# Optimization experiments

Measured on AMD Instinct MI355X. Metric: run time of the kernel, lower is better.

## Reference

```python
import jax, jax.numpy as jnp
from jax import lax

D_MODEL = 1024
BATCH = 8
SEQ = 2048
DEPTH = 2
DEC_BATCH = 32
DEC_SEQ = 64
PAST_LEN = 2048

CHUNK = 64
N_MIXERS = 2
N_GLA_LAYERS = (DEPTH + 1) // 2
N_FOX_LAYERS = DEPTH // 2

GLA_HEADS = 4
GLA_DK = D_MODEL // 2 // GLA_HEADS
GLA_DV = D_MODEL // GLA_HEADS
GLA_HK = GLA_HEADS * GLA_DK
GLA_HV = GLA_HEADS * GLA_DV
GLA_GATE_RANK = 16
GLA_GATE_TAU = 16.0
GLA_IN = 2 * GLA_HK + 2 * GLA_HV + GLA_GATE_RANK

FOX_HEADS = 16
FOX_HD = D_MODEL // FOX_HEADS
FOX_HW = FOX_HEADS * FOX_HD
FOX_IN = 3 * FOX_HW + FOX_HEADS
FOX_QBLOCK = 128
FOX_FORGET_BIAS_INIT = 3.0

D_FF = -(-8 * D_MODEL // (3 * 256)) * 256
EPS = 1e-6
MASK_VALUE = -1e30


def rmsnorm(x, g):
    xf = x.astype(jnp.float32)
    y = xf * lax.rsqrt(jnp.mean(xf * xf, axis=-1, keepdims=True) + EPS)
    return (y * g.astype(jnp.float32)).astype(x.dtype)


def swiglu(h, w_in, w_down):
    gu = h @ w_in
    gate, up = jnp.split(gu, [D_FF], axis=-1)
    return (jax.nn.silu(gate) * up) @ w_down


def gla_recurrence(q, k, v, g, s0):
    B, T = q.shape[:2]
    n = -(-T // CHUNK)
    pad = n * CHUNK - T

    def pad_t(a):
        return jnp.pad(a, ((0, 0), (0, pad), (0, 0), (0, 0)))

    def to_blocks(a):
        return a.reshape(B, n, CHUNK, a.shape[2], a.shape[3]).transpose(1, 0, 3, 2, 4)

    qc = to_blocks(pad_t(q)).astype(jnp.float32)
    kc = to_blocks(pad_t(k)).astype(jnp.float32)
    vc = to_blocks(pad_t(v)).astype(jnp.float32)
    gc = to_blocks(pad_t(g)).astype(jnp.float32)
    b = jnp.cumsum(gc, axis=3)
    b_last = b[:, :, :, -1:, :]
    qe = qc * jnp.exp(b) * (GLA_DK ** -0.5)
    ke = kc * jnp.exp(-b)
    kd = kc * jnp.exp(b_last - b)
    causal = jnp.tril(jnp.ones((CHUNK, CHUNK), dtype=bool))
    a = jnp.where(causal, jnp.einsum('nbhtd,nbhsd->nbhts', qe, ke), 0.0)
    o_intra = jnp.einsum('nbhts,nbhsv->nbhtv', a, vc)

    def step(s, xs):
        qe_c, kd_c, v_c, dec_c = xs
        o = jnp.einsum('bhtd,bhdv->bhtv', qe_c, s)
        s = s * dec_c[..., None] + jnp.einsum('bhsd,bhsv->bhdv', kd_c, v_c)
        return s, o

    s_fin, o_inter = lax.scan(step, s0.astype(jnp.float32),
                              (qe, kd, vc, jnp.exp(b_last[:, :, :, 0, :])))
    o = (o_intra + o_inter).transpose(1, 0, 3, 2, 4).reshape(B, n * CHUNK, GLA_HEADS, GLA_DV)[:, :T]
    return o.astype(q.dtype), s_fin.astype(s0.dtype)


def gla_mixer(h, s0, w_in, w_g2, b_g, norm_g, w_out):
    B, T, _ = h.shape
    proj = h @ w_in
    q, k, v, r, gl = jnp.split(proj, [GLA_HK, 2 * GLA_HK, 2 * GLA_HK + GLA_HV, 2 * GLA_HK + 2 * GLA_HV], axis=-1)
    q = q.reshape(B, T, GLA_HEADS, GLA_DK)
    k = k.reshape(B, T, GLA_HEADS, GLA_DK)
    v = v.reshape(B, T, GLA_HEADS, GLA_DV)
    g = (jax.nn.log_sigmoid((gl @ w_g2 + b_g).astype(jnp.float32)) / GLA_GATE_TAU)
    g = g.reshape(B, T, GLA_HEADS, GLA_DK)
    o, s = gla_recurrence(q, k, v, g, s0)
    o = rmsnorm(o, norm_g.reshape(GLA_HEADS, GLA_DV)).reshape(B, T, GLA_HV)
    return (o * jax.nn.silu(r)) @ w_out, s


def fox_attend(q, k, v, c_q, c_k, q_pos, k_pos):
    s = jnp.einsum('bqhd,bkhd->bhqk', q, k).astype(jnp.float32) * (FOX_HD ** -0.5)
    bias = c_q.transpose(0, 2, 1)[:, :, :, None] - c_k.transpose(0, 2, 1)[:, :, None, :]
    mask = k_pos[None, :] <= q_pos[:, None]
    p = jax.nn.softmax(jnp.where(mask, s + bias, MASK_VALUE), axis=-1)
    return jnp.einsum('bhqk,bkhd->bqhd', p.astype(v.dtype), v)


def fox_project(h, w_in, b_f):
    B, T, _ = h.shape
    proj = h @ w_in
    q, k, v, fl = jnp.split(proj, [FOX_HW, 2 * FOX_HW, 3 * FOX_HW], axis=-1)
    q = q.reshape(B, T, FOX_HEADS, FOX_HD)
    k = k.reshape(B, T, FOX_HEADS, FOX_HD)
    v = v.reshape(B, T, FOX_HEADS, FOX_HD)
    logf = jax.nn.log_sigmoid((fl + b_f).astype(jnp.float32))
    return q, k, v, logf


def fox_mixer_prompt(h, w_in, b_f, w_out):
    B, T, _ = h.shape
    q, k, v, logf = fox_project(h, w_in, b_f)
    c = jnp.cumsum(logf, axis=1)
    nb = T // FOX_QBLOCK
    qb = q.reshape(B, nb, FOX_QBLOCK, FOX_HEADS, FOX_HD).transpose(1, 0, 2, 3, 4)
    cb = c.reshape(B, nb, FOX_QBLOCK, FOX_HEADS).transpose(1, 0, 2, 3)
    pos = jnp.arange(T, dtype=jnp.int32)
    pb = pos.reshape(nb, FOX_QBLOCK)
    o = lax.map(lambda xs: fox_attend(xs[0], k, v, xs[1], c, xs[2], pos), (qb, cb, pb))
    o = o.transpose(1, 0, 2, 3, 4).reshape(B, T, FOX_HW)
    return o @ w_out, k, v, logf.astype(h.dtype)


def fox_mixer_sample(h, k_cache, v_cache, logf_cache, w_in, b_f, w_out):
    B, S, _ = h.shape
    P = k_cache.shape[1]
    q, k, v, logf = fox_project(h, w_in, b_f)
    k_all = jnp.concatenate([k_cache.astype(k.dtype), k], axis=1)
    v_all = jnp.concatenate([v_cache.astype(v.dtype), v], axis=1)
    c = jnp.cumsum(jnp.concatenate([logf_cache.astype(jnp.float32), logf], axis=1), axis=1)
    k_pos = jnp.arange(P + S, dtype=jnp.int32)
    q_pos = P + jnp.arange(S, dtype=jnp.int32)
    o = fox_attend(q, k_all, v_all, c[:, P:], c, q_pos, k_pos).reshape(B, S, FOX_HW)
    return o @ w_out, k, v, logf.astype(h.dtype)


def setup_inputs(seed: int = 0) -> dict:
    key = jax.random.key(seed)
    ks = jax.random.split(key, 24)
    nrm = lambda k, shape, scale: jax.random.normal(k, shape, jnp.float32) * scale
    return {
        "x_prompt": nrm(ks[0], (BATCH, SEQ, D_MODEL), 1.0),
        "x_sample": nrm(ks[1], (DEC_BATCH, DEC_SEQ, D_MODEL), 1.0),
        "state_gla": nrm(ks[2], (N_GLA_LAYERS, DEC_BATCH, GLA_HEADS, GLA_DK, GLA_DV), 0.5),
        "cache_fox_k": nrm(ks[3], (N_FOX_LAYERS, DEC_BATCH, PAST_LEN, FOX_HEADS, FOX_HD), 1.0),
        "cache_fox_v": nrm(ks[4], (N_FOX_LAYERS, DEC_BATCH, PAST_LEN, FOX_HEADS, FOX_HD), 1.0),
        "cache_fox_logf": jax.nn.log_sigmoid(FOX_FORGET_BIAS_INIT + nrm(ks[5], (N_FOX_LAYERS, DEC_BATCH, PAST_LEN, FOX_HEADS), 1.0)),
        "norm_mix": 1.0 + nrm(ks[6], (DEPTH, D_MODEL), 0.02),
        "gla_w_in": nrm(ks[7], (N_GLA_LAYERS, D_MODEL, GLA_IN), D_MODEL ** -0.5),
        "gla_w_g2": nrm(ks[8], (N_GLA_LAYERS, GLA_GATE_RANK, GLA_HK), GLA_GATE_RANK ** -0.5),
        "gla_b_g": nrm(ks[9], (N_GLA_LAYERS, GLA_HK), 0.1),
        "gla_norm": 1.0 + nrm(ks[10], (N_GLA_LAYERS, GLA_HV), 0.02),
        "gla_w_out": nrm(ks[11], (N_GLA_LAYERS, GLA_HV, D_MODEL), GLA_HV ** -0.5),
        "fox_w_in": nrm(ks[12], (N_FOX_LAYERS, D_MODEL, FOX_IN), D_MODEL ** -0.5),
        "fox_b_f": FOX_FORGET_BIAS_INIT + nrm(ks[13], (N_FOX_LAYERS, FOX_HEADS), 0.1),
        "fox_w_out": nrm(ks[14], (N_FOX_LAYERS, FOX_HW, D_MODEL), FOX_HW ** -0.5),
        "norm_ffn": 1.0 + nrm(ks[15], (DEPTH, D_MODEL), 0.02),
        "ffn_w_in": nrm(ks[16], (DEPTH, D_MODEL, 2 * D_FF), D_MODEL ** -0.5),
        "ffn_w_down": nrm(ks[17], (DEPTH, D_FF, D_MODEL), D_FF ** -0.5),
        "norm_final": 1.0 + nrm(ks[18], (D_MODEL,), 0.02),
    }


def reference(x_prompt, x_sample, state_gla, cache_fox_k, cache_fox_v, cache_fox_logf,
              norm_mix, gla_w_in, gla_w_g2, gla_b_g, gla_norm, gla_w_out,
              fox_w_in, fox_b_f, fox_w_out, norm_ffn, ffn_w_in, ffn_w_down, norm_final):
    xp, xs = x_prompt, x_sample
    gla_sp, gla_ss = [], []
    fox_kp, fox_vp, fox_fp, fox_ks, fox_vs, fox_fs = [], [], [], [], [], []
    for i in range(DEPTH):
        j = i // N_MIXERS
        hp = rmsnorm(xp, norm_mix[i])
        hs = rmsnorm(xs, norm_mix[i])
        if i % N_MIXERS == 0:
            s0 = jnp.zeros((xp.shape[0], GLA_HEADS, GLA_DK, GLA_DV), xp.dtype)
            op, sp = gla_mixer(hp, s0, gla_w_in[j], gla_w_g2[j], gla_b_g[j], gla_norm[j], gla_w_out[j])
            os_, ss = gla_mixer(hs, state_gla[j], gla_w_in[j], gla_w_g2[j], gla_b_g[j], gla_norm[j], gla_w_out[j])
            gla_sp.append(sp)
            gla_ss.append(ss)
        else:
            op, kp, vp, fp = fox_mixer_prompt(hp, fox_w_in[j], fox_b_f[j], fox_w_out[j])
            os_, ks_, vs_, fs_ = fox_mixer_sample(hs, cache_fox_k[j], cache_fox_v[j], cache_fox_logf[j],
                                                 fox_w_in[j], fox_b_f[j], fox_w_out[j])
            fox_kp.append(kp); fox_vp.append(vp); fox_fp.append(fp)
            fox_ks.append(ks_); fox_vs.append(vs_); fox_fs.append(fs_)
        xp = xp + op
        xs = xs + os_
        xp = xp + swiglu(rmsnorm(xp, norm_ffn[i]), ffn_w_in[i], ffn_w_down[i])
        xs = xs + swiglu(rmsnorm(xs, norm_ffn[i]), ffn_w_in[i], ffn_w_down[i])
    y_prompt = rmsnorm(xp, norm_final)
    y_sample = rmsnorm(xs, norm_final)
    gla_state_p = jnp.stack(gla_sp, axis=0)
    gla_state_s = jnp.stack(gla_ss, axis=0)
    fox_k_p = jnp.stack(fox_kp, axis=0)
    fox_v_p = jnp.stack(fox_vp, axis=0)
    fox_logf_p = jnp.stack(fox_fp, axis=0)
    fox_k_s = jnp.stack(fox_ks, axis=0)
    fox_v_s = jnp.stack(fox_vs, axis=0)
    fox_logf_s = jnp.stack(fox_fs, axis=0)
    return (y_prompt, y_sample, gla_state_p, fox_k_p, fox_v_p, fox_logf_p,
            gla_state_s, fox_k_s, fox_v_s, fox_logf_s)
```

## Files before the change

kernel.hip:

```cpp
#include <hip/hip_runtime.h>
#include <hip/hip_cooperative_groups.h>
#include <cstdio>
#include <cstdint>
#include <cmath>
namespace cg = cooperative_groups;
#define MK_MULTI 0
namespace pg8 {
#define PG8_LAS __attribute__((address_space(3)))
typedef unsigned short bf16_t;
typedef short bf16x8 __attribute__((ext_vector_type(8)));
typedef float f32x4 __attribute__((ext_vector_type(4)));
typedef unsigned u32x4 __attribute__((ext_vector_type(4)));
constexpr int BM = 256, BK = 64, HALF = 128, HTB = HALF * BK * 2  , STAGE_BYTES = 8 * HTB, NXCD = 8, WGM = 8;

__host__ __device__ __forceinline__ int lds_byte(int r, int c) { const int st = (r >> 4) * 2 + (c >> 5), rr = r & 15, cc = c & 31, ob = rr * 64 + cc * 2; return st * 1024 + (ob ^ (((ob >> 9) & 1) << 5)); }
__host__ __device__ __forceinline__ void stage_rc(int b, int& R, int& C) { const int st = b / 1024, sb = b % 1024, swz = sb ^ (((sb >> 9) & 1) << 5); R = (st >> 1) * 16 + swz / 64; C = (st & 1) * 32 + (swz % 64) / 2; }
__host__ __device__ __forceinline__ int perm32(int rho) { const int n = rho >> 4, i = rho & 15; return 8 * (i >> 2) + 4 * n + (i & 3); }

struct Unit { int pm, pn; };
struct Gemm { const bf16_t* A; const bf16_t* Bt; int M, N, K; };

struct StaticOrder {
    int nM, nN, nwg, G, c;
    __host__ __device__ void init(int M, int N, int G_, int c_) { nM = M / BM; nN = N / BM; nwg = nM * nN; G = G_; c = c_; }
    __host__ __device__ bool next(int i, Unit& u) const {
        const long L = (long)i * G + c; if (L >= nwg) return false;
        int wgid = (int)L; { const int q = nwg / NXCD, r = nwg % NXCD, xcd = wgid % NXCD, off = wgid / NXCD; wgid = (xcd < r ? xcd * (q + 1) : r * (q + 1) + (xcd - r) * q) + off; }
        const int nig = WGM * nN, gid = wgid / nig, fm = gid * WGM, gsz = (nM - fm) < WGM ? (nM - fm) : WGM;
        u.pm = fm + ((wgid % nig) % gsz); u.pn = (wgid % nig) / gsz; return true;
    }
    __device__ __forceinline__ void a_ready(const Unit&) const {}
    __device__ __forceinline__ void done(const Unit&) const {}
};

__device__ __forceinline__ unsigned cvt_pk_bf16(float lo, float hi) { unsigned r; asm volatile("v_cvt_pk_bf16_f32 %0, %1, %2" : "=v"(r) : "v"(lo), "v"(hi)); return r; }
template <class Epi, class Sched, bool ALIGN_EPI = false, bool SP2 = false>
__device__ __forceinline__ void gemm_phase(PG8_LAS unsigned char* lds, const Gemm g, const Sched& S, const Epi& E) {
    const int tid = threadIdx.x, wid = __builtin_amdgcn_readfirstlane(tid >> 6), lane = tid & 63, wr = wid >> 2, wc = wid & 3, fr = lane & 15, fq = lane >> 4;
    const int K = g.K, nt = K / BK;
    unsigned voffA[2], voffB[2];
#pragma unroll
    for (int i = 0; i < 2; ++i) { int R, C; stage_rc(tid * 16 + i * 8192, R, C); const int Rb = Epi::PERM ? ((R & ~31) + perm32(R & 31)) : R;
        voffA[i] = (unsigned)(R * K + C) * 2u; voffB[i] = (unsigned)(Rb * K + C) * 2u; }
    const size_t kstep = (size_t)(BK * 2);
    const size_t hstep = (size_t)HALF * K * 2;
    const size_t tstep = 2 * hstep;
    const unsigned ldsw = (unsigned)wid * 1024u;
    const int aoff = lds_byte(wr * 64 + fr, fq * 8), boff = lds_byte(wc * 32 + fr, fq * 8);
#define PG8_SA(b, h) (((b) * 2 + (h)) * HTB)
#define PG8_SB(b, h) ((4 + (b) * 2 + (h)) * HTB)
#define PG8_STAGE(bufoff, gbase, voff) do { _Pragma("unroll") for (int _i = 0; _i < 2; ++_i) \
        __builtin_amdgcn_global_load_lds((const unsigned*)((const char*)(gbase) + (voff)[_i]), (PG8_LAS unsigned*)(lds + (bufoff) + ldsw + _i * 8192), 16, 0, 0); } while (0)
#define PG8_LDA(dst, b, h) do { _Pragma("unroll") for (int m = 0; m < 4; ++m) _Pragma("unroll") for (int k = 0; k < 2; ++k) dst[m][k] = *(const PG8_LAS bf16x8*)(lds + PG8_SA(b, h) + aoff + m * 2048 + k * 1024); } while (0)
#define PG8_LDB(dst, b, h) do { _Pragma("unroll") for (int n = 0; n < 2; ++n) _Pragma("unroll") for (int k = 0; k < 2; ++k) dst[n][k] = *(const PG8_LAS bf16x8*)(lds + PG8_SB(b, h) + boff + n * 2048 + k * 1024); } while (0)
#define PG8_MMA(ai, bj, At, Bt) do { __builtin_amdgcn_s_setprio(1); _Pragma("unroll") for (int m = 0; m < 4; ++m) _Pragma("unroll") for (int n = 0; n < 2; ++n) _Pragma("unroll") for (int k = 0; k < 2; ++k) \
        acc[ai][bj][m][n] = __builtin_amdgcn_mfma_f32_16x16x32_bf16(Bt[n][k], At[m][k], acc[ai][bj][m][n], 0, 0, 0); __builtin_amdgcn_s_setprio(0); } while (0)
#define PG8_WAIT_V(n) asm volatile("s_waitcnt vmcnt(" #n ")" ::: "memory")
#define PG8_WAIT_L(n) asm volatile("s_waitcnt lgkmcnt(" #n ")" ::: "memory")
#define PG8_BAR __builtin_amdgcn_s_barrier()
#define PG8_SCHED __builtin_amdgcn_sched_barrier(0)
    Unit cur, nxt; int ui = 0;
    if (!S.next(0, cur)) return;
    f32x4 acc[2][2][4][2];
#pragma unroll
    for (int a = 0; a < 2; ++a)
#pragma unroll
        for (int b = 0; b < 2; ++b)
#pragma unroll
            for (int m = 0; m < 4; ++m)
#pragma unroll
                for (int n = 0; n < 2; ++n) acc[a][b][m][n] = (f32x4){0.f, 0.f, 0.f, 0.f};
    bf16x8 At[4][2], B0[2][2], B1[2][2];
    const char* cA = (const char*)g.A + (size_t)cur.pm * tstep; const char* cB = (const char*)g.Bt + (size_t)cur.pn * tstep;
    S.a_ready(cur);
    if constexpr (SP2) {
        PG8_STAGE(PG8_SB(0, 0), cB, voffB); PG8_STAGE(PG8_SB(0, 1), cB + hstep, voffB); PG8_STAGE(PG8_SA(0, 0), cA, voffA); PG8_STAGE(PG8_SA(0, 1), cA + hstep, voffA);
        if (wr == 1) PG8_BAR;
        PG8_WAIT_V(2); PG8_BAR;
        PG8_STAGE(PG8_SB(1, 0), cB + kstep, voffB); PG8_STAGE(PG8_SA(1, 0), cA + kstep, voffA); PG8_STAGE(PG8_SB(1, 1), cB + hstep + kstep, voffB);
        PG8_WAIT_V(6); PG8_BAR;
    } else {
        PG8_STAGE(PG8_SB(0, 0), cB, voffB); PG8_STAGE(PG8_SA(0, 0), cA, voffA); PG8_STAGE(PG8_SB(0, 1), cB + hstep, voffB); PG8_STAGE(PG8_SA(0, 1), cA + hstep, voffA);
        if (wr == 1) PG8_BAR;
        PG8_WAIT_V(4); PG8_BAR;
        PG8_STAGE(PG8_SB(1, 0), cB + kstep, voffB); PG8_STAGE(PG8_SA(1, 0), cA + kstep, voffA); PG8_STAGE(PG8_SB(1, 1), cB + hstep + kstep, voffB);
        PG8_WAIT_V(6); PG8_BAR;
    }
    for (;;) {
        const bool has_next = S.next(ui + 1, nxt);
        const char* nA = has_next ? (const char*)g.A + (size_t)nxt.pm * tstep : cA; const char* nB = has_next ? (const char*)g.Bt + (size_t)nxt.pn * tstep : cB;
        for (int t = 0; t < nt; t += 2) {
            const bool last = (t == nt - 2);
            const char* a1 = cA + (size_t)(t + 1) * kstep;
            const char* a2 = last ? nA : cA + (size_t)(t + 2) * kstep; const char* b2 = last ? nB : cB + (size_t)(t + 2) * kstep;
            const char* a3 = a2 + kstep; const char* b3 = b2 + kstep;
            if (last && has_next) S.a_ready(nxt);
            if constexpr (SP2) {
            PG8_LDB(B0, 0, 0); PG8_LDB(B1, 0, 1); PG8_SCHED; PG8_LDA(At, 0, 0); PG8_STAGE(PG8_SA(1, 1), a1 + hstep, voffA);
            PG8_WAIT_V(8); PG8_WAIT_L(0); PG8_BAR; PG8_MMA(0, 0, At, B0); PG8_MMA(0, 1, At, B1); PG8_BAR; PG8_SCHED;
            PG8_LDA(At, 0, 1); PG8_STAGE(PG8_SB(0, 0), b2, voffB); PG8_STAGE(PG8_SB(0, 1), b2 + hstep, voffB); PG8_STAGE(PG8_SA(0, 0), a2, voffA);
            PG8_WAIT_V(8); PG8_WAIT_L(0); PG8_BAR; PG8_MMA(1, 0, At, B0); PG8_MMA(1, 1, At, B1); PG8_BAR; PG8_SCHED;
            PG8_LDB(B0, 1, 0); PG8_LDB(B1, 1, 1); PG8_SCHED; PG8_LDA(At, 1, 0); PG8_STAGE(PG8_SA(0, 1), a2 + hstep, voffA);
            PG8_WAIT_V(8); PG8_WAIT_L(0); PG8_BAR; PG8_MMA(0, 0, At, B0); PG8_MMA(0, 1, At, B1); PG8_BAR; PG8_SCHED;
            PG8_LDA(At, 1, 1); PG8_STAGE(PG8_SB(1, 0), b3, voffB); PG8_STAGE(PG8_SB(1, 1), b3 + hstep, voffB); PG8_STAGE(PG8_SA(1, 0), a3, voffA);
            PG8_WAIT_V(8); PG8_WAIT_L(0); PG8_BAR; PG8_MMA(1, 0, At, B0); PG8_MMA(1, 1, At, B1); PG8_BAR; PG8_SCHED;
            } else {
            PG8_LDB(B0, 0, 0); PG8_SCHED; PG8_LDA(At, 0, 0); PG8_STAGE(PG8_SA(1, 1), a1 + hstep, voffA);
            PG8_WAIT_L(8); PG8_BAR; PG8_WAIT_L(0); PG8_MMA(0, 0, At, B0); PG8_BAR; PG8_SCHED;
            PG8_LDB(B1, 0, 1); PG8_STAGE(PG8_SB(0, 0), b2, voffB);
            PG8_BAR; PG8_WAIT_L(0); PG8_MMA(0, 1, At, B1); PG8_BAR;
            PG8_LDA(At, 0, 1); PG8_STAGE(PG8_SA(0, 0), a2, voffA);
            PG8_BAR; PG8_WAIT_L(0); PG8_MMA(1, 0, At, B0); PG8_BAR; PG8_SCHED;
            PG8_STAGE(PG8_SB(0, 1), b2 + hstep, voffB);
            PG8_WAIT_V(6); PG8_BAR; PG8_MMA(1, 1, At, B1); PG8_BAR;
            PG8_LDB(B0, 1, 0); PG8_SCHED; PG8_LDA(At, 1, 0); PG8_STAGE(PG8_SA(0, 1), a2 + hstep, voffA);
            PG8_WAIT_L(8); PG8_BAR; PG8_WAIT_L(0); PG8_MMA(0, 0, At, B0); PG8_BAR; PG8_SCHED;
            PG8_LDB(B1, 1, 1); PG8_STAGE(PG8_SB(1, 0), b3, voffB);
            PG8_BAR; PG8_WAIT_L(0); PG8_MMA(0, 1, At, B1); PG8_BAR;
            PG8_LDA(At, 1, 1); PG8_STAGE(PG8_SA(1, 0), a3, voffA);
            PG8_BAR; PG8_WAIT_L(0); PG8_MMA(1, 0, At, B0); PG8_BAR; PG8_SCHED;
            PG8_STAGE(PG8_SB(1, 1), b3 + hstep, voffB);
            PG8_WAIT_V(6); PG8_BAR; PG8_MMA(1, 1, At, B1); PG8_BAR;
            }
        }
        if constexpr (ALIGN_EPI) { if (wr == 0) PG8_BAR; }
        if constexpr (!Epi::AFTER_DRAIN) { E(acc, cur, wr, wc, fr, fq); S.done(cur); }
        if (!has_next) break;
#pragma unroll
        for (int a = 0; a < 2; ++a)
#pragma unroll
            for (int b = 0; b < 2; ++b)
#pragma unroll
                for (int m = 0; m < 4; ++m)
#pragma unroll
                    for (int n = 0; n < 2; ++n) acc[a][b][m][n] = (f32x4){0.f, 0.f, 0.f, 0.f};
        cur = nxt; cA = nA; cB = nB; ++ui;
        if constexpr (ALIGN_EPI) { if (wr == 1) PG8_BAR; }
    }
    PG8_WAIT_V(0);
    if constexpr (!ALIGN_EPI) { if (wr == 0) PG8_BAR; }
    PG8_BAR;
    if constexpr (Epi::AFTER_DRAIN) { E.fused(acc, cur, wr, wc, fr, fq, lds, wid, lane); S.done(cur); }
#undef PG8_SA
#undef PG8_SB
#undef PG8_STAGE
#undef PG8_LDA
#undef PG8_LDB
#undef PG8_MMA
#undef PG8_WAIT_V
#undef PG8_WAIT_L
#undef PG8_BAR
#undef PG8_SCHED
}
}

#define LAS __attribute__((address_space(3)))
typedef unsigned short bf16_t;
typedef short bf16x8 __attribute__((ext_vector_type(8)));
typedef float f32x4 __attribute__((ext_vector_type(4)));
typedef float f32x16 __attribute__((ext_vector_type(16)));
typedef unsigned u32x4 __attribute__((ext_vector_type(4)));
typedef unsigned u32x2 __attribute__((ext_vector_type(2)));

#ifndef MK_MULTI
#define MK_MULTI 0
#endif

constexpr int DM = 1024, MP = 16384, MS = 2048, MT = MP + MS;
constexpr int NPROJ = 3328, NPJ = 3072, DFF = 2816;
constexpr float EPS = 1e-6f;
constexpr float LOG2E = 1.4426950408889634f;
constexpr float QSCALE2 = 0.125f * LOG2E;
constexpr size_t O_Y = 0, O_GSP = 18874368, O_FKP = 19922944, O_FVP = 36700160, O_FLP = 53477376, O_GSS = 53739520, O_FKS = 57933824, O_FVS = 60030976, O_FLS = 62128128;
constexpr size_t MiB = 1u << 20;
constexpr size_t WS_CTL = 0, CTL_BYTES = 2 * MiB;
constexpr size_t WS_SS = 65536;
constexpr size_t WS_WGIN = 2 * MiB, WS_WFIN = 9 * MiB, WS_WGOUT = 16 * MiB, WS_WFOUT = 18 * MiB, WS_WFFI = 20 * MiB  , WS_WFFD = 42 * MiB  ;
constexpr size_t WS_XB = 54 * MiB, WS_XR = 90 * MiB, WS_PROJ = 162 * MiB, WS_GL = 270 * MiB, WS_DST = 272 * MiB, WS_DEC = 400 * MiB, WS_SPREV = 401 * MiB;
constexpr size_t WS_OG = 465 * MiB, WS_ACT = 501 * MiB, WS_CP = 600 * MiB, WS_CS = 601 * MiB, WS_END = 606 * MiB;
constexpr int LDS_BYTES = 135168;

struct Args {
    const float* in[19];
    float* out; unsigned char* ws;
    int ph_lo, ph_hi;
};
enum { I_XP = 0, I_XS, I_STATE, I_CK, I_CV, I_CLF, I_NMIX, I_GWIN, I_GWG2, I_GBG, I_GNORM, I_GWOUT, I_FWIN, I_FBF, I_FWOUT, I_NFFN, I_FFIN, I_FFDN, I_NFIN };

__device__ __forceinline__ float bf2f(unsigned u) { return __uint_as_float(u << 16); }
__device__ __forceinline__ unsigned f2bf(float f) { unsigned u = __float_as_uint(f); return (u + 0x7fffu + ((u >> 16) & 1u)) >> 16; }
__device__ __forceinline__ unsigned pk(float lo, float hi) { return pg8::cvt_pk_bf16(lo, hi); }
__device__ __forceinline__ float wave_sum(float v) {
#pragma unroll
    for (int o = 1; o < 64; o <<= 1) v += __shfl_xor(v, o);
    return v;
}
__device__ __forceinline__ float log_sigmoid(float z) { return fminf(z, 0.f) - __logf(1.f + __expf(-fabsf(z))); }
__device__ __forceinline__ int crow(int r, int hi) { return (r & 3) + 8 * (r >> 2) + 4 * hi; }
__device__ __forceinline__ float dot4(f32x4 v) { return (v[0] * v[0] + v[1] * v[1]) + (v[2] * v[2] + v[3] * v[3]); }
#define MFMA32(a, b, c) __builtin_amdgcn_mfma_f32_32x32x16_bf16((a), (b), (c), 0, 0, 0)

#define XB_TMO      128
#define XB_XCNT(j)  (256  + 64 * (j))
#define XB_XSUB(j)  (1280 + 64 * (j))
#define XB_XGEN(j)  (2304 + 64 * (j))
#define XB_TOP      3328
#define XB_TOPGEN   3392
#define XCD_BAR_WORDS 3456
#define XB_SPIN_CAP (1u << 18)

__device__ __forceinline__ unsigned xb_ld(unsigned* p)              { return __hip_atomic_load(p, __ATOMIC_RELAXED, __HIP_MEMORY_SCOPE_AGENT); }
__device__ __forceinline__ unsigned xb_add(unsigned* p, unsigned v) { return __hip_atomic_fetch_add(p, v, __ATOMIC_RELAXED, __HIP_MEMORY_SCOPE_AGENT); }
__device__ __forceinline__ unsigned xb_xcc_id() { return (unsigned)__builtin_amdgcn_s_getreg((3 << 11) | 20) & 0xFu; }
#define XB_SPIN(cond, bar) do { unsigned _sp = 0; while (cond) { __builtin_amdgcn_s_sleep(1); \
    if ((++_sp & 255u) == 0u) { if (xb_ld(&(bar)[XB_TMO])) break; if (_sp > XB_SPIN_CAP) { atomicAdd(&(bar)[XB_TMO], 1u); break; } } } } while (0)

struct XcdBarrier {
    unsigned* bar; unsigned x;
    volatile LAS unsigned* st;
};

__device__ __forceinline__ XcdBarrier xcd_barrier_post(unsigned* bar, volatile LAS unsigned* st) {
    XcdBarrier b; b.bar = bar; b.x = xb_xcc_id(); b.st = st;
    if (threadIdx.x == 0) (void)xb_add(&bar[XB_XCNT(b.x)], 1u);
    return b;
}
__device__ __forceinline__ void xcd_barrier_complete(unsigned* bar, unsigned x, unsigned& nloc, unsigned& nx) {
    const unsigned G = gridDim.x * gridDim.y * gridDim.z;
    unsigned sum, cnt, mine, sp = 0u;
    for (;;) {
        sum = 0u; cnt = 0u; mine = 0u;
#pragma unroll
        for (unsigned j = 0; j < 16; ++j) { const unsigned c = xb_ld(&bar[XB_XCNT(j)]); sum += c; cnt += (c > 0u) ? 1u : 0u; mine = (j == x) ? c : mine; }
        if (sum == G) break;
        __builtin_amdgcn_s_sleep(1);
        if ((++sp & 255u) == 0u) { if (xb_ld(&bar[XB_TMO])) break; if (sp > XB_SPIN_CAP) { atomicAdd(&bar[XB_TMO], 1u); break; } }
    }
    nloc = mine > 0u ? mine : 1u; nx = cnt > 0u ? cnt : 1u;
}

__device__ __forceinline__ void xcd_barrier(const XcdBarrier& b) {
    asm volatile("s_waitcnt vmcnt(0)" ::: "memory");
    __syncthreads();
    if (threadIdx.x == 0) {
        unsigned* bar = b.bar;
        __builtin_amdgcn_s_waitcnt(0);
        unsigned nloc = b.st[0], nx = b.st[1];
        if (nloc == 0u) { xcd_barrier_complete(bar, b.x, nloc, nx); b.st[0] = nloc; b.st[1] = nx; }
        const unsigned old = xb_add(&bar[XB_XSUB(b.x)], 1u);
        const unsigned gen = old / nloc;
        if (old + 1u == (gen + 1u) * nloc) {
            __builtin_amdgcn_fence(__ATOMIC_RELEASE, "agent");
            asm volatile("s_waitcnt vmcnt(0)" ::: "memory");
            const unsigned og = xb_add(&bar[XB_TOP], 1u);
            const unsigned tg = og / nx;
            if (og + 1u == (tg + 1u) * nx) xb_add(&bar[XB_TOPGEN], 1u);
            else XB_SPIN(xb_ld(&bar[XB_TOPGEN]) == tg, bar);
            __builtin_amdgcn_fence(__ATOMIC_ACQUIRE, "agent");
            xb_add(&bar[XB_XGEN(b.x)], 1u);
            asm volatile("s_waitcnt vmcnt(0)" ::: "memory");
        } else {
            XB_SPIN(xb_ld(&bar[XB_XGEN(b.x)]) == gen, bar);
            __builtin_amdgcn_fence(__ATOMIC_ACQUIRE, "agent");
            asm volatile("s_waitcnt vmcnt(0)" ::: "memory");
        }
    }
    __syncthreads();
}

__device__ __forceinline__ void tr_item(const float* __restrict__ W, int K, int N, int nsrc0, bf16_t* WT, int drow0, const float* __restrict__ gain, LAS float* scr, int k0, int lane) {
    const int n = nsrc0 + (lane & 31);
    float wv_[32];
    const float* wp_ = W + (size_t)(k0 + (lane >> 5)) * N + ((n < N) ? n : 0);
#pragma unroll
    for (int i = 0; i < 32; ++i) wv_[i] = wp_[(size_t)(2 * i) * N];
#pragma unroll
    for (int i = 0; i < 32; ++i) {
        const int kk = 2 * i + (lane >> 5);
        float v = (n < N) ? wv_[i] : 0.f;
        if (gain) v *= gain[k0 + kk];
        scr[kk * 33 + (lane & 31)] = v;
    }
    asm volatile("s_waitcnt lgkmcnt(0)" ::: "memory");
    const int c = lane & 7;
#pragma unroll
    for (int j = 0; j < 4; ++j) {
        const int nn = (lane >> 3) + 8 * j; const LAS float* s = scr + (8 * c) * 33 + nn;
        u32x4 o; o.x = pk(s[0 * 33], s[1 * 33]); o.y = pk(s[2 * 33], s[3 * 33]); o.z = pk(s[4 * 33], s[5 * 33]); o.w = pk(s[6 * 33], s[7 * 33]);
        *(u32x4*)(WT + (size_t)(drow0 + nn) * K + k0 + 8 * c) = o;
    }
    asm volatile("s_waitcnt lgkmcnt(0)" ::: "memory");
}

__device__ __forceinline__ void convert_weights(const Args& a, LAS unsigned char* lds, int sel, int gw, int NGW) {
    const int tid = threadIdx.x, lane = tid & 63, wave = tid >> 6;
    LAS float* scr = (LAS float*)(lds + wave * 16384);
    unsigned char* ws = a.ws;
    constexpr int I_IN = 16 * 104, I_OUT = 16 * 32, I_FI = 16 * 176, I_FD = 44 * 32;
    constexpr int NITEMS = I_IN + I_OUT + I_FI + I_FD;
    for (int it = gw; it < NITEMS; it += NGW) {
        int r = it;
        if (r < I_IN) { const int kb = r / 104, nb = r % 104; tr_item(a.in[sel ? I_FWIN : I_GWIN], 1024, 3088, 32 * nb, (bf16_t*)(ws + (sel ? WS_WFIN : WS_WGIN)), 32 * nb, a.in[I_NMIX] + sel * 1024, scr, 64 * kb, lane); continue; } r -= I_IN;
        if (r < I_OUT) { const int kb = r / 32, nb = r % 32; tr_item(a.in[sel ? I_FWOUT : I_GWOUT], 1024, 1024, 32 * nb, (bf16_t*)(ws + (sel ? WS_WFOUT : WS_WGOUT)), 32 * nb, nullptr, scr, 64 * kb, lane); continue; } r -= I_OUT;
        if (r < I_FI) { const int kb = r / 176, nb = r % 176, ns = 32 * nb, bj = ns / DFF, j = ns % DFF, drow = 256 * (j / 128) + 128 * bj + (j % 128);
            tr_item(a.in[I_FFIN] + (size_t)sel * 1024 * 5632, 1024, 5632, ns, (bf16_t*)(ws + WS_WFFI + (size_t)sel * 11 * MiB), drow, a.in[I_NFFN] + sel * 1024, scr, 64 * kb, lane); continue; } r -= I_FI;
        { const int kb = r / 32, nb = r % 32;
            tr_item(a.in[I_FFDN] + (size_t)sel * DFF * 1024, DFF, 1024, 32 * nb, (bf16_t*)(ws + WS_WFFD + (size_t)sel * 6 * MiB), 32 * nb, nullptr, scr, 64 * kb, lane); }
    }
}
__device__ __forceinline__ void p0_prologue(const Args& a, LAS unsigned char* lds, int vcu, int G) {
    const int tid = threadIdx.x, lane = tid & 63, wave = tid >> 6;
    const int gw = vcu * 8 + wave, NGW = G * 8;
    unsigned char* ws = a.ws;
    convert_weights(a, lds, 0, gw, NGW);
    if (G != 256 || MK_MULTI) convert_weights(a, lds, 1, gw, NGW);
    float* ss0 = (float*)(ws + WS_SS);
    bf16_t* XB = (bf16_t*)(ws + WS_XB);
    for (int m0 = gw; m0 < MT; m0 += 3 * NGW) {
        f32x4 v[3][4];
#pragma unroll
        for (int q = 0; q < 3; ++q) { const int m = m0 + q * NGW; if (m < MT) { const float* xr = (m < MP) ? a.in[I_XP] + (size_t)m * DM : a.in[I_XS] + (size_t)(m - MP) * DM;
#pragma unroll
            for (int j = 0; j < 4; ++j) v[q][j] = ((const f32x4*)xr)[lane + 64 * j]; } }
#pragma unroll
        for (int q = 0; q < 3; ++q) { const int m = m0 + q * NGW; if (m < MT) { float s = 0.f;
#pragma unroll
            for (int j = 0; j < 4; ++j) s += dot4(v[q][j]);
            s = wave_sum(s);
            if (lane == 0) ss0[m] = s;
#pragma unroll
            for (int j = 0; j < 4; ++j) { u32x2 o; o.x = pk(v[q][j][0], v[q][j][1]); o.y = pk(v[q][j][2], v[q][j][3]); ((u32x2*)(XB + (size_t)m * DM))[lane + 64 * j] = o; } } }
    }
// ... 492 lines not shown
#pragma unroll 1
    for (int t = 0; t < NT; t += 3) { PSTEP(t, R1); PSTEP(t + 1, R2); PSTEP(t + 2, R0); }
#undef PSTEP
    WAIT_P(0, R0); WAIT_P(0, R1); WAIT_P(0, R2);
    lrun += __shfl_xor(lrun, 32);
    const float inv = 1.f / lrun;
    bf16_t* og = (bf16_t*)(a.ws + WS_OG) + qrow * DM + h * 64;
#pragma unroll
    for (int db = 0; db < 2; ++db)
#pragma unroll
        for (int j = 0; j < 4; ++j) { u32x2 o; o.x = pk(ot[db][4 * j] * inv, ot[db][4 * j + 1] * inv); o.y = pk(ot[db][4 * j + 2] * inv, ot[db][4 * j + 3] * inv);
            *(u32x2*)(og + 32 * db + 8 * j + 4 * hi) = o; }
}

struct TileRegs2 { u32x4 k[4], v[4]; float ck; };
__device__ __forceinline__ void sload2(TileRegs2& R, const Args& a, int b, int h, int t, const float* cbase, int st) {
#pragma unroll
    for (int q = 0; q < 2; ++q) {
        const int item = st + 256 * q, kvl = item >> 3, ch = item & 7, kp = item >> 4, c4 = item & 15;
        if (t < 32) {
            const float* kptr = a.in[I_CK] + (((size_t)b * 2048 + 64 * t + kvl) * 16 + h) * 64 + 8 * ch;
            R.k[2 * q] = *(const u32x4*)kptr; R.k[2 * q + 1] = *(const u32x4*)(kptr + 4);
            const float* vptr = a.in[I_CV] + (((size_t)b * 2048 + 64 * t + 2 * kp) * 16 + h) * 64 + 4 * c4;
            R.v[2 * q] = *(const u32x4*)vptr; R.v[2 * q + 1] = *(const u32x4*)(vptr + 1024);
        } else {
            const size_t rowbase = (size_t)(MP + b * 64);
            const bf16_t* qkv = (const bf16_t*)(a.ws + WS_PROJ);
            R.k[2 * q] = *(const u32x4*)(qkv + (rowbase + kvl) * NPJ + 1024 + h * 64 + 8 * ch);
            const bf16_t* vptr = qkv + (rowbase + 2 * kp) * NPJ + 2048 + h * 64 + 4 * c4;
            const u32x2 x0 = *(const u32x2*)vptr, x1 = *(const u32x2*)(vptr + NPJ);
            R.v[2 * q].x = x0.x; R.v[2 * q].y = x0.y; R.v[2 * q + 1].x = x1.x; R.v[2 * q + 1].y = x1.y;
        }
    }
    R.ck = cbase[64 * t + (st & 63)];
}
__device__ __forceinline__ void sload2a(TileRegs2& R, const Args& a, int b, int h, int t, const float* cbase, int st) {
#pragma unroll
    for (int q = 0; q < 2; ++q) {
        const int item = st + 256 * q, kvl = item >> 3, ch = item & 7, kp = item >> 4, c4 = item & 15;
        const float* kptr = a.in[I_CK] + (((size_t)b * 2048 + 64 * t + kvl) * 16 + h) * 64 + 8 * ch;
        gld16(R.k[2 * q], kptr); gld16(R.k[2 * q + 1], kptr + 4);
        const float* vptr = a.in[I_CV] + (((size_t)b * 2048 + 64 * t + 2 * kp) * 16 + h) * 64 + 4 * c4;
        gld16(R.v[2 * q], vptr); gld16(R.v[2 * q + 1], vptr + 1024);
    }
    gld4(R.ck, cbase + 64 * t + (st & 63));
}
#define WAIT_R2(N, R) asm volatile("s_waitcnt vmcnt(" #N ")" : "+v"(R.k[0]), "+v"(R.k[1]), "+v"(R.k[2]), "+v"(R.k[3]), "+v"(R.v[0]), "+v"(R.v[1]), "+v"(R.v[2]), "+v"(R.v[3]), "+v"(R.ck))
__device__ __forceinline__ void sstore2(const TileRegs2& R, LAS unsigned char* buf, bool f32src, int st) {
    LAS unsigned* VT32 = (LAS unsigned*)(buf + AT_VOFF);
#pragma unroll
    for (int q = 0; q < 2; ++q) {
        const int item = st + 256 * q, kvl = item >> 3, ch = item & 7, kp = item >> 4, c4 = item & 15;
        if (f32src) {
            const u32x4 k0 = R.k[2 * q], k1 = R.k[2 * q + 1];
            u32x4 o; o.x = pk(__uint_as_float(k0.x), __uint_as_float(k0.y)); o.y = pk(__uint_as_float(k0.z), __uint_as_float(k0.w));
            o.z = pk(__uint_as_float(k1.x), __uint_as_float(k1.y)); o.w = pk(__uint_as_float(k1.z), __uint_as_float(k1.w));
            *(LAS u32x4*)(buf + (kvl * AT_KS + 8 * ch) * 2) = o;
#pragma unroll
            for (int i = 0; i < 4; ++i) VT32[(4 * c4 + i) * (AT_VS / 2) + kp] = pk(__uint_as_float(R.v[2 * q][i]), __uint_as_float(R.v[2 * q + 1][i]));
        } else {
            *(LAS u32x4*)(buf + (kvl * AT_KS + 8 * ch) * 2) = R.k[2 * q];
            const u32x4 v0 = R.v[2 * q], v1 = R.v[2 * q + 1];
            VT32[(4 * c4 + 0) * (AT_VS / 2) + kp] = (v0.x & 0xffffu) | (v1.x << 16);
            VT32[(4 * c4 + 1) * (AT_VS / 2) + kp] = (v0.x >> 16) | (v1.x & 0xffff0000u);
            VT32[(4 * c4 + 2) * (AT_VS / 2) + kp] = (v0.y & 0xffffu) | (v1.y << 16);
            VT32[(4 * c4 + 3) * (AT_VS / 2) + kp] = (v0.y >> 16) | (v1.y & 0xffff0000u);
        }
    }
    if (st < 64) { const float c = -R.ck * LOG2E; const unsigned h1 = f2bf(c); const float r1 = c - bf2f(h1); const unsigned h2 = f2bf(r1); const unsigned h3 = f2bf(r1 - bf2f(h2));
        u32x2 o; o.x = h1 | (h2 << 16); o.y = h3; ((LAS u32x2*)(buf + AT_COFF))[st] = o; }
}
__device__ __forceinline__ void attn_unit_sample(const Args& a, LAS unsigned char* lds, int b, int h) {
    int tid_ = threadIdx.x; asm volatile("" : "+v"(tid_));
    const int tid = tid_, lane = tid & 63, w = __builtin_amdgcn_readfirstlane(tid >> 6), l31 = lane & 31, hi = lane >> 5;
    const float* cbase = (const float*)(a.ws + WS_CS) + (size_t)(b * 16 + h) * 2112;
    if (w >= 2 && w < 6) {
        const int st = tid - 128;
        TileRegs2 R0, R1, R2, R3;
        sload2(R0, a, b, h, 32, cbase, st); sload2a(R1, a, b, h, 31, cbase, st); sload2a(R2, a, b, h, 30, cbase, st); sload2a(R3, a, b, h, 29, cbase, st);
        sstore2(R0, lds, false, st);
        sload2a(R0, a, b, h, 28, cbase, st);
        __syncthreads();
#define SSTEP(tt, RR) do { WAIT_R2(27, RR); sstore2(RR, lds + (((tt) + 1) & 1) * AT_BUF, true, st); sload2a(RR, a, b, h, (27 - (tt)) > 0 ? 27 - (tt) : 0, cbase, st); __syncthreads(); } while (0)
#pragma unroll 1
        for (int t = 0; t < 32; t += 4) { SSTEP(t, R1); SSTEP(t + 1, R2); SSTEP(t + 2, R3); SSTEP(t + 3, R0); }
        SSTEP(32, R1);
#undef SSTEP
        WAIT_R2(0, R0); WAIT_R2(0, R1); WAIT_R2(0, R2); WAIT_R2(0, R3);
    } else {
        const bool active = w < 2;
        const int qpos = 2048 + 32 * (w & 1) + l31;
        const size_t qrow = (size_t)(MP + b * 64 + 32 * (w & 1) + l31);
        const bf16_t* qkv = (const bf16_t*)(a.ws + WS_PROJ);
        bf16x8 qf[4];
#pragma unroll
        for (int ks = 0; ks < 4; ++ks) qf[ks] = *(const bf16x8*)(qkv + qrow * NPJ + h * 64 + 16 * ks + 8 * hi);
        const float cq2 = cbase[qpos] * LOG2E;
        float mrun = -INFINITY, lrun = 0.f;
        f32x16 ot[2]; ot[0] = f32x16{}; ot[1] = f32x16{};
        __syncthreads();
#pragma unroll 1
        for (int tt = 0; tt < 33; ++tt) {
            if (active) attn_tile<false>(lds + (tt & 1) * AT_BUF, qf, nullptr, cq2, qpos, 64 * (32 - tt), tt == 0, mrun, lrun, ot, l31, hi);
            __syncthreads();
        }
        if (active) {
            lrun += __shfl_xor(lrun, 32);
            const float inv = 1.f / lrun;
            bf16_t* og = (bf16_t*)(a.ws + WS_OG) + qrow * DM + h * 64;
#pragma unroll
            for (int db = 0; db < 2; ++db)
#pragma unroll
                for (int j = 0; j < 4; ++j) { u32x2 o; o.x = pk(ot[db][4 * j] * inv, ot[db][4 * j + 1] * inv); o.y = pk(ot[db][4 * j + 2] * inv, ot[db][4 * j + 3] * inv);
                    *(u32x2*)(og + 32 * db + 8 * j + 4 * hi) = o; }
        }
    }
}

__device__ __forceinline__ void fox_attention(const Args& a, LAS unsigned char* lds, int vcu, int G) {
#pragma unroll 1
    for (int pass = 0; pass < 2; ++pass) {
        if ((pass ^ (vcu & 1)) == 0) {
#ifdef ATT_DUP_PROMPT
          for (int rep2_ = 0; rep2_ < 2; ++rep2_)
#endif
            if (G == 256) {
                const int bh = vcu >> 1, s0 = 2 * (vcu & 1);
#pragma unroll 1
                for (int i = 0; i < 4; ++i) attn_unit_prompt(a, lds, bh >> 4, bh & 15, (i & 1) ? s0 + (i >> 1) : 7 - s0 - (i >> 1));
            } else {
#pragma unroll 1
                for (int u = vcu; u < 1024; u += G) attn_unit_prompt(a, lds, (u & 127) >> 4, u & 15, 7 - (u >> 7));
            }
        } else {
#ifdef ATT_DUP_SAMPLE
            for (int rep3_ = 0; rep3_ < 2; ++rep3_)
#endif
#pragma unroll 1
            for (int u = vcu; u < 512; u += G) attn_unit_sample(a, lds, u >> 4, u & 15);
        }
    }
}

#ifndef PH_MASK
#define PH_MASK 0x7fff
#endif
#define IN(k) (((PH_MASK >> (k)) & 1) && a.ph_lo <= (k) && (k) < a.ph_hi)
#define SEAM(k) do { if (IN(k) && IN((k) + 1)) { if ((k) == 0) cg::this_grid().sync(); else xcd_barrier(xbar); } } while (0)
#ifndef DUP_MASK
#define DUP_MASK 0
#endif
#define REP(k) _Pragma("unroll 1") for (int rep_ = 0; rep_ < ((((DUP_MASK) >> (k)) & 1) ? 2 : 1); ++rep_)
#define REPSYNC(k) do { if ((((DUP_MASK) >> (k)) & 1)) xcd_barrier(xbar); } while (0)
template <int L> __device__ __forceinline__ void common_gemms(const Args& a, LAS unsigned char* lds, int G, int bx, const XcdBarrier& xbar) {
    unsigned char* ws = a.ws;
    float* SS = (float*)(ws + WS_SS);
    bf16_t* XB = (bf16_t*)(ws + WS_XB); float* XR = (float*)(ws + WS_XR); bf16_t* OG = (bf16_t*)(ws + WS_OG); bf16_t* ACT = (bf16_t*)(ws + WS_ACT);
    constexpr int po = L ? 11 : 5;
    if (IN(po)) { pg8::Gemm g{OG, (const bf16_t*)(ws + (L ? WS_WFOUT : WS_WGOUT)), MT, DM, DM}; pg8::StaticOrder S; S.init(MT, DM, G, bx);
        EpiResid E{L ? XR : a.in[I_XP], L ? XR + (size_t)MP * DM : a.in[I_XS], XR, XB, SS + (L ? 3 : 1) * 32768};
        pg8::gemm_phase<EpiResid, pg8::StaticOrder, true, true>(lds, g, S, E);
        if (L == 0 && G == 256 && !MK_MULTI && bx >= 32) convert_weights(a, lds, 1, (bx - 32) * 8 + (int)(threadIdx.x >> 6), 224 * 8); }
    SEAM(po);
    if (IN(po + 1)) REP(po + 1) { pg8::Gemm g{XB, (const bf16_t*)(ws + WS_WFFI + (size_t)L * 11 * MiB), MT, 2 * DFF, DM}; pg8::StaticOrder S; S.init(MT, 2 * DFF, G, bx);
        EpiSwiglu E{SS + (L ? 3 : 1) * 32768, ACT}; pg8::gemm_phase<EpiSwiglu, pg8::StaticOrder, true, true>(lds, g, S, E); REPSYNC(po + 1); }
    SEAM(po + 1);
    if (IN(po + 2)) { pg8::Gemm g{ACT, (const bf16_t*)(ws + WS_WFFD + (size_t)L * 6 * MiB), MT, DM, DFF}; pg8::StaticOrder S; S.init(MT, DM, G, bx);
        EpiResid E{XR, XR + (size_t)MP * DM, XR, XB, SS + (L ? 4 : 2) * 32768};
        pg8::gemm_phase<EpiResid, pg8::StaticOrder, true, true>(lds, g, S, E); }
    SEAM(po + 2);
}
constexpr int NPH = 15;
__global__ void __launch_bounds__(512, 2) fwd(Args a) {
    extern __shared__ __attribute__((aligned(16))) unsigned char lds_raw[];
    LAS unsigned char* lds = (LAS unsigned char*)lds_raw;
    const int G = gridDim.x, bx = blockIdx.x;
    const int vcu = (G % 8 == 0) ? (bx % 8) * (G / 8) + bx / 8 : bx;
    unsigned char* ws = a.ws;
    float* SS = (float*)(ws + WS_SS);
    bf16_t* XB = (bf16_t*)(ws + WS_XB); bf16_t* PROJ = (bf16_t*)(ws + WS_PROJ);

    volatile LAS unsigned* MISC = (volatile LAS unsigned*)(lds + 131072);
    if (threadIdx.x < 64) MISC[threadIdx.x] = 0u;
    __syncthreads();
    XcdBarrier xbar; xbar.bar = (unsigned*)ws; xbar.x = 0; xbar.st = nullptr;
    if (a.ph_hi - a.ph_lo > 1) xbar = xcd_barrier_post((unsigned*)ws, MISC + 8);
    if (IN(0)) REP(0) { p0_prologue(a, lds, vcu, G); REPSYNC(0); }
    SEAM(0);
    if (IN(1)) { pg8::Gemm g{XB, (const bf16_t*)(ws + WS_WGIN), MT, NPROJ, DM}; pg8::StaticOrder S; S.init(MT, NPROJ, G, bx);
        EpiGlaProj E{SS, PROJ, (float*)(ws + WS_GL)}; pg8::gemm_phase<EpiGlaProj, pg8::StaticOrder, true, true>(lds, g, S, E); }
    SEAM(1);
    if (IN(2)) REP(2) {
        { GlaPre pf; if (vcu < 1152) gla_prefetch(pf, a, vcu >> 2, vcu & 3);
#pragma unroll 1
        for (int it = vcu; it < 1152; it += G) gla_item<0>(a, lds, it >> 2, it & 3, pf, (it + G < 1152) ? it + G : -1); }
        REPSYNC(2); }
    SEAM(2);
    if (IN(3)) REP(3) { gla_scan(a, vcu, G); REPSYNC(3); }
    SEAM(3);
    if (IN(4)) REP(4) {
        { GlaPre pf; if (vcu < 1152) gla_prefetch(pf, a, vcu >> 2, vcu & 3);
#pragma unroll 1
        for (int it = vcu; it < 1152; it += G) gla_item<1>(a, lds, it >> 2, it & 3, pf, (it + G < 1152) ? it + G : -1); }
        REPSYNC(4); }
    SEAM(4);
    common_gemms<0>(a, lds, G, bx, xbar);
    if (IN(8)) { pg8::Gemm g{XB, (const bf16_t*)(ws + WS_WFIN), MT, NPROJ, DM}; pg8::StaticOrder S; S.init(MT, NPROJ, G, bx);
        EpiFoxProj E{SS + 2 * 32768, PROJ, a.out, a.in[I_FBF]}; pg8::gemm_phase<EpiFoxProj, pg8::StaticOrder, true, true>(lds, g, S, E); }
    SEAM(8);
    if (IN(9)) REP(9) { fox_cumsum(a, lds, vcu, G); REPSYNC(9); }
    SEAM(9);
    if (IN(10)) REP(10) { fox_attention(a, lds, vcu, G); REPSYNC(10); }
    SEAM(10);
    common_gemms<1>(a, lds, G, bx, xbar);
#ifdef EXTRA_SYNCS
    for (int i_ = 0; i_ < EXTRA_SYNCS; ++i_) xcd_barrier(xbar);
#endif
    if (IN(14)) p_final(a, vcu, G);
#undef IN
#undef SEAM
}

extern "C" void kernel_launch(void* const* d_in, const int* in_sizes, int n_in, void* d_out, int out_size, void* d_ws, size_t ws_size, hipStream_t stream) {
    static int grid = 0;
    if (grid == 0) {
        if (n_in != 19 || ws_size < WS_END || out_size != 62160896) { fprintf(stderr, "kernel_launch: unexpected problem shape (n_in %d, out %d, ws %zu)\n", n_in, out_size, ws_size); grid = -1; return; }
        if (hipFuncSetAttribute((const void*)fwd, hipFuncAttributeMaxDynamicSharedMemorySize, LDS_BYTES) != hipSuccess) { fprintf(stderr, "kernel_launch: hipFuncSetAttribute failed\n"); grid = -1; return; }
        int dev = 0, cus = 0, per_cu = 0;
        (void)hipGetDevice(&dev); (void)hipDeviceGetAttribute(&cus, hipDeviceAttributeMultiprocessorCount, dev);
        (void)hipOccupancyMaxActiveBlocksPerMultiprocessor(&per_cu, (const void*)fwd, 512, LDS_BYTES);
        (void)hipGetLastError();
        if (per_cu < 1) per_cu = 1;
        grid = cus * 1;
        if (grid <= 0) grid = 256;
    }
    if (grid < 0) return;
    (void)hipMemsetAsync((char*)d_ws + WS_CTL, 0, CTL_BYTES, stream);
    Args a{};
    for (int i = 0; i < 19; ++i) a.in[i] = (const float*)d_in[i];
    a.out = (float*)d_out; a.ws = (unsigned char*)d_ws;
#if MK_MULTI
    for (int ph = 0; ph < NPH; ++ph) { a.ph_lo = ph; a.ph_hi = ph + 1; hipLaunchKernelGGL(fwd, dim3(grid), dim3(512), LDS_BYTES, stream, a); }
#else
    a.ph_lo = 0; a.ph_hi = NPH;
    void* args[] = {&a};
    hipError_t e = hipLaunchCooperativeKernel((const void*)fwd, dim3(grid), dim3(512), args, LDS_BYTES, stream);
    if (e != hipSuccess) fprintf(stderr, "kernel_launch: cooperative launch failed: %s (grid %d)\n", hipGetErrorString(e), grid);
#endif
}
```

Before: 1.743 ms.

## Split-K the sample-row FFN down GEMM to balance tail across blocks

For the FFN down-projection, the prompt rows keep the existing tiled GEMM, while the 2048 sample rows are computed split-K. Each of the 256 blocks takes one output tile and a slice of K and writes fp32 partials to a new workspace region. After an XCD barrier, a reduction pass sums the partials with the residual, writes the fp32 and bf16 activations, and computes the squared-norm stats. This targets the tail imbalance from 256x256 tiles against the grid size, at the cost of extra partial-buffer traffic, an added barrier and a larger workspace.

```diff
diff --git a/kernel.hip b/kernel.hip
--- a/kernel.hip
+++ b/kernel.hip
@@ -18,7 +18,7 @@
 __host__ __device__ __forceinline__ int perm32(int rho) { const int n = rho >> 4, i = rho & 15; return 8 * (i >> 2) + 4 * n + (i & 3); }
 
 struct Unit { int pm, pn; };
-struct Gemm { const bf16_t* A; const bf16_t* Bt; int M, N, K; };
+struct Gemm { const bf16_t* A; const bf16_t* Bt; int M, N, K; int ld; };
 
 struct StaticOrder {
     int nM, nN, nwg, G, c;
@@ -37,7 +37,7 @@
 template <class Epi, class Sched, bool ALIGN_EPI = false, bool SP2 = false>
 __device__ __forceinline__ void gemm_phase(PG8_LAS unsigned char* lds, const Gemm g, const Sched& S, const Epi& E) {
     const int tid = threadIdx.x, wid = __builtin_amdgcn_readfirstlane(tid >> 6), lane = tid & 63, wr = wid >> 2, wc = wid & 3, fr = lane & 15, fq = lane >> 4;
-    const int K = g.K, nt = K / BK;
+    const int K = g.ld ? g.ld : g.K, nt = g.K / BK;
     unsigned voffA[2], voffB[2];
 #pragma unroll
     for (int i = 0; i < 2; ++i) { int R, C; stage_rc(tid * 16 + i * 8192, R, C); const int Rb = Epi::PERM ? ((R & ~31) + perm32(R & 31)) : R;
@@ -177,7 +177,7 @@
 constexpr size_t WS_SS = 65536;
 constexpr size_t WS_WGIN = 2 * MiB, WS_WFIN = 9 * MiB, WS_WGOUT = 16 * MiB, WS_WFOUT = 18 * MiB, WS_WFFI = 20 * MiB  , WS_WFFD = 42 * MiB  ;
 constexpr size_t WS_XB = 54 * MiB, WS_XR = 90 * MiB, WS_PROJ = 162 * MiB, WS_GL = 270 * MiB, WS_DST = 272 * MiB, WS_DEC = 400 * MiB, WS_SPREV = 401 * MiB;
-constexpr size_t WS_OG = 465 * MiB, WS_ACT = 501 * MiB, WS_CP = 600 * MiB, WS_CS = 601 * MiB, WS_END = 606 * MiB;
+constexpr size_t WS_OG = 465 * MiB, WS_ACT = 501 * MiB, WS_CP = 600 * MiB, WS_CS = 601 * MiB, WS_PART = 606 * MiB  , WS_END = 672 * MiB;
 constexpr int LDS_BYTES = 135168;
 
 struct Args {
@@ -976,6 +976,43 @@
 #endif
 #define REP(k) _Pragma("unroll 1") for (int rep_ = 0; rep_ < ((((DUP_MASK) >> (k)) & 1) ? 2 : 1); ++rep_)
 #define REPSYNC(k) do { if ((((DUP_MASK) >> (k)) & 1)) xcd_barrier(xbar); } while (0)
+struct SliceOrder {
+    int pm, pn;
+    __device__ __forceinline__ bool next(int i, pg8::Unit& u) const { if (i > 0) return false; u.pm = pm; u.pn = pn; return true; }
+    __device__ __forceinline__ void a_ready(const pg8::Unit&) const {}
+    __device__ __forceinline__ void done(const pg8::Unit&) const {}
+};
+struct EpiPartial {
+    static constexpr bool PERM = true, AFTER_DRAIN = false;
+    float* part;
+    __device__ __forceinline__ void operator()(const pg8::f32x4 (&acc)[2][2][4][2], const pg8::Unit& u, int wr, int wc, int fr, int fq) const {
+#pragma unroll
+        for (int ai = 0; ai < 2; ++ai)
+#pragma unroll
+            for (int m = 0; m < 4; ++m) { float* rowp = part + (size_t)(ai * 128 + wr * 64 + m * 16 + fr) * 256 + wc * 32 + 8 * fq;
+#pragma unroll
+                for (int bj = 0; bj < 2; ++bj) { *(f32x4*)(rowp + bj * 128) = acc[ai][bj][m][0]; *(f32x4*)(rowp + bj * 128 + 4) = acc[ai][bj][m][1]; } }
+    }
+};
+__device__ __forceinline__ void ffd_sample_rows(const Args& a, int vcu, int G, float* ssout) {
+    const int tid = threadIdx.x, lane = tid & 63, wave = tid >> 6;
+    const int gw = vcu * 8 + wave, NGW = G * 8;
+    float* XR = (float*)(a.ws + WS_XR); bf16_t* XB = (bf16_t*)(a.ws + WS_XB); const float* PART = (const float*)(a.ws + WS_PART);
+    for (int r = gw; r < MS; r += NGW) {
+        const int pml = r >> 8, rr = r & 255; const size_t row = (size_t)(MP + r);
+        f32x4 acc[4];
+#pragma unroll
+        for (int pn = 0; pn < 4; ++pn) { acc[pn] = *(const f32x4*)(XR + row * DM + pn * 256 + 4 * lane);
+#pragma unroll
+            for (int sl = 0; sl < 8; ++sl) acc[pn] += *(const f32x4*)(PART + ((size_t)((pml * 4 + pn) * 8 + sl) * 256 + rr) * 256 + 4 * lane); }
+        float sq = 0.f;
+#pragma unroll
+        for (int pn = 0; pn < 4; ++pn) { sq += dot4(acc[pn]); *(f32x4*)(XR + row * DM + pn * 256 + 4 * lane) = acc[pn];
+            u32x2 o; o.x = pk(acc[pn][0], acc[pn][1]); o.y = pk(acc[pn][2], acc[pn][3]); *(u32x2*)(XB + row * DM + pn * 256 + 4 * lane) = o; }
+        sq = wave_sum(sq);
+        if (lane == 0) ssout[row] = sq;
+    }
+}
 template <int L> __device__ __forceinline__ void common_gemms(const Args& a, LAS unsigned char* lds, int G, int bx, const XcdBarrier& xbar) {
     unsigned char* ws = a.ws;
     float* SS = (float*)(ws + WS_SS);
@@ -989,9 +1026,24 @@
     if (IN(po + 1)) REP(po + 1) { pg8::Gemm g{XB, (const bf16_t*)(ws + WS_WFFI + (size_t)L * 11 * MiB), MT, 2 * DFF, DM}; pg8::StaticOrder S; S.init(MT, 2 * DFF, G, bx);
         EpiSwiglu E{SS + (L ? 3 : 1) * 32768, ACT}; pg8::gemm_phase<EpiSwiglu, pg8::StaticOrder, true, true>(lds, g, S, E); REPSYNC(po + 1); }
     SEAM(po + 1);
-    if (IN(po + 2)) { pg8::Gemm g{ACT, (const bf16_t*)(ws + WS_WFFD + (size_t)L * 6 * MiB), MT, DM, DFF}; pg8::StaticOrder S; S.init(MT, DM, G, bx);
-        EpiResid E{XR, XR + (size_t)MP * DM, XR, XB, SS + (L ? 4 : 2) * 32768};
-        pg8::gemm_phase<EpiResid, pg8::StaticOrder, true, true>(lds, g, S, E); }
+    if (IN(po + 2)) {
+        const bf16_t* W = (const bf16_t*)(ws + WS_WFFD + (size_t)L * 6 * MiB);
+        if (G == 256 && !MK_MULTI) {
+            { pg8::Gemm g{ACT, W, MP, DM, DFF, 0}; pg8::StaticOrder S; S.init(MP, DM, G, bx);
+              EpiResid E{XR, XR + (size_t)MP * DM, XR, XB, SS + (L ? 4 : 2) * 32768};
+              pg8::gemm_phase<EpiResid, pg8::StaticOrder, true, true>(lds, g, S, E); }
+            { const int un = bx >> 3, sl = bx & 7, kb0 = (sl < 6) ? 3 * sl : 18 + 2 * (sl - 6), kbn = (sl < 6) ? 3 : 2;
+              pg8::Gemm g{ACT + 128 * kb0, W + 128 * kb0, MT, DM, 128 * kbn, DFF}; SliceOrder S{64 + (un >> 2), un & 3};
+              EpiPartial E{(float*)(ws + WS_PART) + (size_t)(un * 8 + sl) * 65536};
+              pg8::gemm_phase<EpiPartial, SliceOrder, true, true>(lds, g, S, E); }
+            xcd_barrier(xbar);
+            ffd_sample_rows(a, (bx % 8) * (G / 8) + bx / 8, G, SS + (L ? 4 : 2) * 32768);
+        } else {
+            pg8::Gemm g{ACT, W, MT, DM, DFF, 0}; pg8::StaticOrder S; S.init(MT, DM, G, bx);
+            EpiResid E{XR, XR + (size_t)MP * DM, XR, XB, SS + (L ? 4 : 2) * 32768};
+            pg8::gemm_phase<EpiResid, pg8::StaticOrder, true, true>(lds, g, S, E);
+        }
+    }
     SEAM(po + 2);
 }
 constexpr int NPH = 15;
```

Result: faster. 1.708 ms (-2.0%).
